# Optimization experiments

Measured on AMD Instinct MI355X. Metric: run time of the kernel, lower is better.

## Reference

```python
import math
import jax
import jax.numpy as jnp
from jax import lax
import numpy as np

D_MODEL = 2048
BATCH = 4
SEQ = 2048
DEPTH = 1
DEC_BATCH = 128
DEC_SEQ = 1

D_MIX = 2 * D_MODEL
D_A = D_MIX // 2
HA_DK = 128
HA_DV = 128
H_A = D_A // HA_DK
D_B = D_MIX - D_A
B_HEADDIM = 64
H_B = D_B // B_HEADDIM
B_NGROUPS = 8
HEADS_PER_GROUP = H_B // B_NGROUPS
B_DSTATE = 128
CONV_W = 4
CONV_DIM = D_B + 2 * B_NGROUPS * B_DSTATE
D_IN_PROJ = 4 * D_A + D_B + CONV_DIM + H_B
D_FF = 4 * D_MODEL
N_MOD = 6
CHUNK_A = 16
CHUNK_B = 64
EPS = 1e-6


def _rms(x):
    xf = x.astype(jnp.float32)
    return (xf * lax.rsqrt(jnp.mean(xf * xf, axis=-1, keepdims=True) + EPS)).astype(x.dtype)


def _pad_time(a, n_pad):
    return jnp.pad(a, [(0, 0), (0, n_pad)] + [(0, 0)] * (a.ndim - 2))


def _to_chunks(a, chunk):
    b, t = a.shape[:2]
    return jnp.moveaxis(a.reshape((b, t // chunk, chunk) + a.shape[2:]), 1, 0)


def _from_chunks(a, t):
    a = jnp.moveaxis(a, 0, 1)
    return a.reshape((a.shape[0], a.shape[1] * a.shape[2]) + a.shape[3:])[:, :t]


def hgrn2_recurrence(q, log_f, k, v, s0):
    t = q.shape[1]
    chunk = min(CHUNK_A, t)
    n_pad = (-t) % chunk
    q, log_f, k, v = [_to_chunks(_pad_time(a.astype(jnp.float32), n_pad), chunk) for a in (q, log_f, k, v)]
    causal = jnp.tril(jnp.ones((chunk, chunk), dtype=bool))

    def step(s, inp):
        qc, lfc, kc, vc = inp
        b = jnp.cumsum(lfc, axis=1)
        qg = qc * jnp.exp(b)
        kg = kc * jnp.exp(-b)
        scores = jnp.where(causal, jnp.einsum('bthk,bshk->bhts', qg, kg), 0.0)
        o = jnp.einsum('bhts,bshv->bthv', scores, vc) + jnp.einsum('bthk,bhkv->bthv', qg, s)
        b_end = b[:, -1]
        k_end = kc * jnp.exp(b_end[:, None] - b)
        s_new = jnp.exp(b_end)[..., None] * s + jnp.einsum('bshk,bshv->bhkv', k_end, vc)
        return s_new, o

    s_fin, o = lax.scan(step, s0.astype(jnp.float32), (q, log_f, k, v))
    return _from_chunks(o, t), s_fin


def ssd_recurrence(x, dt, a, b_in, c_in, h0):
    t = x.shape[1]
    chunk = min(CHUNK_B, t)
    n_pad = (-t) % chunk
    x, dt, b_in, c_in = [_to_chunks(_pad_time(u.astype(jnp.float32), n_pad), chunk) for u in (x, dt, b_in, c_in)]
    causal = jnp.tril(jnp.ones((chunk, chunk), dtype=bool))

    def step(h, inp):
        xc, dtc, bc, cc = inp
        bh = jnp.repeat(bc, HEADS_PER_GROUP, axis=2)
        ch = jnp.repeat(cc, HEADS_PER_GROUP, axis=2)
        cum = jnp.cumsum(dtc * a, axis=1)
        seg = cum[:, :, None, :] - cum[:, None, :, :]
        decay = jnp.exp(jnp.where(causal[None, :, :, None], seg, -jnp.inf))
        scores = jnp.einsum('bthn,bshn->btsh', ch, bh) * decay * dtc[:, None, :, :]
        y = (jnp.einsum('btsh,bshp->bthp', scores, xc)
             + jnp.einsum('bthn,bhpn->bthp', ch, h) * jnp.exp(cum)[..., None])
        w_end = jnp.exp(cum[:, -1:] - cum) * dtc
        h_new = (jnp.exp(cum[:, -1])[:, :, None, None] * h
                 + jnp.einsum('bshn,bshp->bhpn', bh * w_end[..., None], xc))
        return h_new, y

    h_fin, y = lax.scan(step, h0.astype(jnp.float32), (x, dt, b_in, c_in))
    return _from_chunks(y, t), h_fin


def causal_conv(u, buf, w, b):
    t = u.shape[1]
    full = jnp.concatenate([buf.astype(u.dtype), u], axis=1)
    out = b
    for i in range(CONV_W):
        out = out + full[:, i:i + t] * w[i]
    return jax.nn.silu(out), full[:, full.shape[1] - (CONV_W - 1):]


def _layer(x, c, s_hgrn, s_ssm, s_conv, w_ada, b_ada, g_pre_mix, g_post_mix, g_pre_mlp, g_post_mlp,
           w_in, lb, hgrn_norm, conv_w, conv_b, dt_bias, a_log, d_skip, ssd_norm, w_out, w_up, w_down):
    bsz, t, _ = x.shape
    mod = jnp.einsum('bd,de->be', jax.nn.silu(c), w_ada) + b_ada
    sh1, sc1, gt1, sh2, sc2, gt2 = jnp.split(mod[:, None, :], N_MOD, axis=-1)

    h = _rms(x) * g_pre_mix * (1 + sc1) + sh1
    proj = jnp.einsum('btd,de->bte', h, w_in)
    bounds = np.cumsum([D_A, D_A, D_A, D_A, D_B, CONV_DIM]).tolist()
    q, f_logit, i_in, g_out, z, xbc, dt_raw = jnp.split(proj, bounds, axis=-1)

    f = lb + (1.0 - lb) * jax.nn.sigmoid(f_logit.astype(jnp.float32))
    qa = jax.nn.silu(q).reshape(bsz, t, H_A, HA_DK)
    log_f = jnp.log(f).reshape(bsz, t, H_A, HA_DK)
    ka = (1.0 - f).reshape(bsz, t, H_A, HA_DK)
    va = i_in.reshape(bsz, t, H_A, HA_DV)
    o_a, s_hgrn_new = hgrn2_recurrence(qa, log_f, ka, va, s_hgrn)
    o_a = _rms(o_a.astype(x.dtype)).reshape(bsz, t, D_A) * hgrn_norm * jax.nn.silu(g_out)

    xbc, s_conv_new = causal_conv(xbc, s_conv, conv_w, conv_b)
    xs, b_in, c_in = jnp.split(xbc, [D_B, D_B + B_NGROUPS * B_DSTATE], axis=-1)
    xs = xs.reshape(bsz, t, H_B, B_HEADDIM)
    dt = jax.nn.softplus(dt_raw.astype(jnp.float32) + dt_bias)
    a = -jnp.exp(a_log.astype(jnp.float32))
    y, s_ssm_new = ssd_recurrence(xs, dt, a, b_in.reshape(bsz, t, B_NGROUPS, B_DSTATE),
                                  c_in.reshape(bsz, t, B_NGROUPS, B_DSTATE), s_ssm)
    y = (y.astype(x.dtype) + d_skip[:, None] * xs).reshape(bsz, t, D_B)
    yz = (y * jax.nn.silu(z)).reshape(bsz, t, B_NGROUPS, D_B // B_NGROUPS)
    o_b = _rms(yz).reshape(bsz, t, D_B) * ssd_norm

    mix = jnp.einsum('bte,ed->btd', jnp.concatenate([o_a, o_b], axis=-1), w_out)
    x = x + gt1 * (_rms(mix) * g_post_mix)

    h = _rms(x) * g_pre_mlp * (1 + sc2) + sh2
    m = jnp.einsum('btf,fd->btd', jnp.square(jax.nn.relu(jnp.einsum('btd,df->btf', h, w_up))), w_down)
    x = x + gt2 * (_rms(m) * g_post_mlp)
    return x, s_hgrn_new.astype(x.dtype), s_ssm_new.astype(x.dtype), s_conv_new


def setup_inputs(seed: int = 0) -> dict:
    key = jax.random.key(seed)
    ks = jax.random.split(key, 28)
    f32 = jnp.float32

    def nrm(k, shape, scale):
        return jax.random.normal(k, shape, f32) * scale

    dt0 = jnp.exp(jax.random.uniform(ks[18], (DEPTH, H_B), f32, math.log(1e-3), math.log(1e-1)))
    return {
        'x_prompt': nrm(ks[0], (BATCH, SEQ, D_MODEL), 1.0),
        'x_sample': nrm(ks[1], (DEC_BATCH, DEC_SEQ, D_MODEL), 1.0),
        'c_prompt': nrm(ks[2], (BATCH, D_MODEL), 1.0),
        'c_sample': nrm(ks[3], (DEC_BATCH, D_MODEL), 1.0),
        'state_hgrn': nrm(ks[4], (DEPTH, DEC_BATCH, H_A, HA_DK, HA_DV), 0.3),
        'state_ssm': nrm(ks[5], (DEPTH, DEC_BATCH, H_B, B_HEADDIM, B_DSTATE), 0.1),
        'state_conv': nrm(ks[6], (DEPTH, DEC_BATCH, CONV_W - 1, CONV_DIM), 1.0),
        'w_ada': nrm(ks[7], (DEPTH, D_MODEL, N_MOD * D_MODEL), 0.5 * D_MODEL ** -0.5),
        'b_ada': nrm(ks[8], (DEPTH, N_MOD * D_MODEL), 0.02),
        'norm_pre_mix': 1.0 + nrm(ks[9], (DEPTH, D_MODEL), 0.02),
        'norm_post_mix': 1.0 + nrm(ks[10], (DEPTH, D_MODEL), 0.02),
        'norm_pre_mlp': 1.0 + nrm(ks[11], (DEPTH, D_MODEL), 0.02),
        'norm_post_mlp': 1.0 + nrm(ks[12], (DEPTH, D_MODEL), 0.02),
        'w_in': nrm(ks[13], (DEPTH, D_MODEL, D_IN_PROJ), D_MODEL ** -0.5),
        'hgrn_lb_logits': nrm(ks[14], (DEPTH + 1, D_A), 0.1),
        'hgrn_norm': 1.0 + nrm(ks[15], (DEPTH, D_A), 0.02),
        'conv_w': nrm(ks[16], (DEPTH, CONV_W, CONV_DIM), CONV_W ** -0.5),
        'conv_b': nrm(ks[17], (DEPTH, CONV_DIM), 0.02),
        'dt_bias': dt0 + jnp.log(-jnp.expm1(-dt0)),
        'a_log': jnp.log(jax.random.uniform(ks[19], (DEPTH, H_B), f32, 1.0, 16.0)),
        'd_skip': 1.0 + nrm(ks[20], (DEPTH, H_B), 0.1),
        'ssd_norm': 1.0 + nrm(ks[21], (DEPTH, D_B), 0.02),
        'w_out': nrm(ks[22], (DEPTH, D_MIX, D_MODEL), D_MIX ** -0.5),
        'w_up': nrm(ks[23], (DEPTH, D_MODEL, D_FF), D_MODEL ** -0.5),
        'w_down': nrm(ks[24], (DEPTH, D_FF, D_MODEL), D_FF ** -0.5),
    }


def reference(x_prompt, x_sample, c_prompt, c_sample, state_hgrn, state_ssm, state_conv,
              w_ada, b_ada, norm_pre_mix, norm_post_mix, norm_pre_mlp, norm_post_mlp,
              w_in, hgrn_lb_logits, hgrn_norm, conv_w, conv_b, dt_bias, a_log, d_skip, ssd_norm,
              w_out, w_up, w_down):
    lb_all = jnp.cumsum(jax.nn.softmax(hgrn_lb_logits.astype(jnp.float32), axis=0), axis=0)
    dtp = x_prompt.dtype
    zero_hgrn = jnp.zeros((BATCH, H_A, HA_DK, HA_DV), dtp)
    zero_ssm = jnp.zeros((BATCH, H_B, B_HEADDIM, B_DSTATE), dtp)
    zero_conv = jnp.zeros((BATCH, CONV_W - 1, CONV_DIM), dtp)
    xp, xs = x_prompt, x_sample
    hp_l, sp_l, cp_l, hs_l, ss_l, cs_l = [], [], [], [], [], []
    for l in range(DEPTH):
        lp = (w_ada[l], b_ada[l], norm_pre_mix[l], norm_post_mix[l], norm_pre_mlp[l], norm_post_mlp[l],
              w_in[l], lb_all[l], hgrn_norm[l], conv_w[l], conv_b[l], dt_bias[l], a_log[l], d_skip[l],
              ssd_norm[l], w_out[l], w_up[l], w_down[l])
        xp, hp, sp, cp = _layer(xp, c_prompt, zero_hgrn, zero_ssm, zero_conv, *lp)
        xs, hs, ss, cs = _layer(xs, c_sample, state_hgrn[l], state_ssm[l], state_conv[l], *lp)
        hp_l.append(hp); sp_l.append(sp); cp_l.append(cp)
        hs_l.append(hs); ss_l.append(ss); cs_l.append(cs)
    return (xp, xs, jnp.stack(hp_l), jnp.stack(sp_l), jnp.stack(cp_l),
            jnp.stack(hs_l), jnp.stack(ss_l), jnp.stack(cs_l))
```

## Files before the change

### kernel.hip

```cpp
#include <hip/hip_runtime.h>
#include <cstdio>
#include <cstdint>

#ifndef MK_N_LAUNCHES
#define MK_N_LAUNCHES 1
#endif

namespace pg8 {
#define PG8_LAS __attribute__((address_space(3)))
typedef unsigned short bf16_t;
typedef short bf16x8 __attribute__((ext_vector_type(8)));
typedef float f32x4 __attribute__((ext_vector_type(4)));
typedef unsigned u32x4 __attribute__((ext_vector_type(4)));
constexpr int BM = 256, BK = 64, HALF = 128, HTB = HALF * BK * 2, STAGE_BYTES = 8 * HTB, NXCD = 8, WGM = 8;

__host__ __device__ __forceinline__ int lds_byte(int r, int c) { const int st = (r >> 4) * 2 + (c >> 5), rr = r & 15, cc = c & 31, ob = rr * 64 + cc * 2; return st * 1024 + (ob ^ (((ob >> 9) & 1) << 5)); }
__host__ __device__ __forceinline__ void stage_rc(int b, int& R, int& C) { const int st = b / 1024, sb = b % 1024, swz = sb ^ (((sb >> 9) & 1) << 5); R = (st >> 1) * 16 + swz / 64; C = (st & 1) * 32 + (swz % 64) / 2; }
__host__ __device__ __forceinline__ int perm32(int rho) { const int n = rho >> 4, i = rho & 15; return 8 * (i >> 2) + 4 * n + (i & 3); }

struct Unit { int pm, pn, ks; };
struct Gemm { const bf16_t* A; const bf16_t* Bt; int K, nt; };

struct FullOrder {
    int nM, nN, nwg, G, c;
// ... 206 lines not shown
constexpr size_t O_YP = 0, O_HP = 17039360, O_SP = 18087936, O_CP = 19136512, O_HS = 19185664, O_SS = 52740096, O_CS = 86294528, O_END = 87867392;

constexpr size_t MiB = 1u << 20;
constexpr size_t WS_CTL = 0, CTL_ZERO_BYTES = 1 * MiB;
constexpr size_t WS_WIN = 1 * MiB;
constexpr size_t WS_WOUT = 58 * MiB;
constexpr size_t WS_WUP = 74 * MiB;
constexpr size_t WS_WDOWN = 106 * MiB;
constexpr size_t WS_MOD = 138 * MiB;
constexpr size_t WS_HN = 145 * MiB;
constexpr size_t WS_PROJ = 178 * MiB;
constexpr size_t WS_RA = 414 * MiB;
constexpr size_t WS_SLABDT = WS_RA + 57 * MiB, WS_DTB = WS_RA + 65 * MiB;
constexpr size_t WS_RB = 481 * MiB;
constexpr size_t WS_RC = 546 * MiB;
constexpr size_t WS_END = 611 * MiB;
constexpr int CW_BAR = 4096, CW_Q = 8192;

constexpr int RING_BYTES = 131072, LDSCTL_OFF = RING_BYTES, MISC_OFF = LDSCTL_OFF + 320, LDS_BYTES = 147456;

#define GAS __attribute__((address_space(1)))
#define LAS __attribute__((address_space(3)))
typedef unsigned short bf16;
typedef unsigned v4u __attribute__((ext_vector_type(4)));
typedef unsigned v2u __attribute__((ext_vector_type(2)));
typedef float f32x4 __attribute__((ext_vector_type(4)));
typedef float f32x2 __attribute__((ext_vector_type(2)));
typedef short bf16x8 __attribute__((ext_vector_type(8)));
typedef GAS unsigned gu32;
#define RLX_AGENT __ATOMIC_RELAXED, __HIP_MEMORY_SCOPE_AGENT
#define LDS_WAIT() asm volatile("s_waitcnt lgkmcnt(0)" ::: "memory")
// ... 237 lines not shown

    if (IN(2)) REPLOOP(2) {
        PHASE_ARGS();
        { pg8::Gemm g{HN, WIN_T, D, D / 64}; pg8::FullOrder S; S.init(MP / 256, 56, G, bid);
          pg8::EpiBf16<0> E{PROJ, LDP};
          pg8::gemm_phase<pg8::EpiBf16<0>, pg8::FullOrder, PG8_ALIGN, PG8_SP2>(lds, g, S, E); }
        { pg8::Gemm g{HN, WIN_T, D, D / 64 / KS_IN}; pg8::SplitOrder S{32 * KS_IN, 56, 57 * KS_IN, 32, 3, G, bid};
          pg8::EpiSlab E{SLAB_IN, LDP, 32, SLAB_DT, MP};
          pg8::gemm_phase<pg8::EpiSlab, pg8::SplitOrder, PG8_ALIGN, PG8_SP2>(lds, g, S, E); }
    }
    SEAM(2);

    if (IN(3)) REPLOOP(3) {
        PHASE_ARGS();
        PHASE_IDS();
        const int n4 = MS * LDP / 4;
        for (int i = bid * NTHR + tid; i < n4; i += G * NTHR) {
            const int e = 4 * i, r = e / LDP, c = e - r * LDP;
            f32x4 s = (f32x4){0.f, 0.f, 0.f, 0.f};
#pragma unroll
            for (int k = 0; k < KS_IN; ++k) s += *(const f32x4*)(SLAB_IN + ((size_t)k * 128 + r) * LDP + c);
            *(GAS v2u*)(PROJ + (size_t)(MP + r) * LDP + c) = (v2u){pk2(s[0], s[1]), pk2(s[2], s[3])};
        }
        const float* dtb = AIN(I_DTB);
        for (int i = bid * NTHR + tid; i < MR * 32; i += G * NTHR) {
            const int row = i >> 5, h = i & 31; float s = 0.f;
            if (row < MP) {
#pragma unroll
                for (int k = 0; k < KS_IN; ++k) s += SLAB_DT[((size_t)k * MP + row) * 32 + h];
            } else {
#pragma unroll
                for (int k = 0; k < KS_IN; ++k) s += SLAB_IN[((size_t)k * 128 + (row - MP)) * LDP + C_DT + h];
            }
            DTB[i] = softplusf_(s + dtb[h]);
        }
    }
    SEAM(3);

    if (IN(4)) REPLOOP(4) {
        PHASE_ARGS();
        PHASE_IDS();
        const float* lbl = AIN(I_LB);
        const float* convw = AIN(I_CONVW); const float* convb = AIN(I_CONVB);
        for (int u = bid; u < 128; u += G) {
            const int r = lane & 31, lh = lane >> 5, tq = wave, kp = lane;
            const int tt = wave >> 2, ct = wave & 3;
            if (u < 64) {
                const int b = u >> 4, h = u & 15;
                LAS unsigned char* QG = lds; LAS unsigned char* KG = lds + 17408; LAS unsigned char* KGT = lds + 34816; LAS unsigned char* VT = lds + 53248; LAS unsigned char* ST = lds + 71680;
                LAS float* EC = (LAS float*)(lds + 106496); LAS float* TOT = (LAS float*)(lds + 107008);
                for (int i = tid; i < 34816 / 16; i += NTHR) ((LAS v4u*)ST)[i] = (v4u){0u, 0u, 0u, 0u};
                const int k0 = 2 * kp;
                const float lb0 = sigmoidf_(lbl[h * 128 + k0] - lbl[D + h * 128 + k0]), lb1 = sigmoidf_(lbl[h * 128 + k0 + 1] - lbl[D + h * 128 + k0 + 1]);
                const int kt = wave >> 1, vt0 = 2 * (wave & 1);
                f32x16 accS[2];
#pragma unroll
                for (int i = 0; i < 2; ++i)
#pragma unroll
                    for (int e = 0; e < 16; ++e) accS[i][e] = 0.f;
                for (int c0 = 0; c0 < 2048; c0 += 64) {
                    const size_t row0 = (size_t)b * 2048 + c0;
                    unsigned qw[8], fw[8], vw[8];
                    { const GAS char* pq = (const GAS char*)(PROJ + (row0 + 8 * tq) * LDP + h * 128);
                      int lo = 4 * kp; asm volatile("" : "+v"(lo));
#pragma unroll
                      for (int i = 0; i < 8; ++i) { qw[i] = *(const GAS unsigned*)(pq + (i * LDP + C_Q) * 2 + lo); fw[i] = *(const GAS unsigned*)(pq + (i * LDP + C_F) * 2 + lo); vw[i] = *(const GAS unsigned*)(pq + (i * LDP + C_I) * 2 + lo); } }
                    float kk[2][8], cs[2][8];
#pragma unroll
                    for (int e = 0; e < 2; ++e) { const float lb = e ? lb1 : lb0; float run = 0.f;
#pragma unroll
                        for (int i = 0; i < 8; ++i) { const float x = fmaxf(e ? bfhi(fw[i]) : bflo(fw[i]), -30.f); const float ex = __expf(-x), sg = __builtin_amdgcn_rcpf(1.f + ex);
                            const float f = lb + (1.f - lb) * sg; kk[e][i] = (1.f - lb) * ex * sg; run += __logf(f); cs[e][i] = run; }
                        TOT[tq * 128 + k0 + e] = run; }
                    __syncthreads();
#pragma unroll
                    for (int e = 0; e < 2; ++e) { float off = 0.f;
#pragma unroll
                        for (int q = 0; q < 7; ++q) off += (q < tq) ? TOT[q * 128 + k0 + e] : 0.f;
#pragma unroll
                        for (int i = 0; i < 8; ++i) cs[e][i] += off; }
                    { unsigned kgt0[4], kgt1[4];
#pragma unroll
                      for (int i = 0; i < 8; i += 2) {
                          float qg[2][2], kg[2][2];
#pragma unroll
                          for (int d = 0; d < 2; ++d)
#pragma unroll
                              for (int e = 0; e < 2; ++e) { const float bb = cs[e][i + d], eb = __expf(bb), enb = __expf(-bb); const float qv = e ? bfhi(qw[i + d]) : bflo(qw[i + d]);
                                  qg[d][e] = siluf_(qv) * eb; kg[d][e] = kk[e][i + d] * enb; }
#pragma unroll
                          for (int d = 0; d < 2; ++d) { *(LAS unsigned*)(QG + (8 * tq + i + d) * 272 + k0 * 2) = cvtpk(qg[d][0], qg[d][1]); *(LAS unsigned*)(KG + (8 * tq + i + d) * 272 + k0 * 2) = cvtpk(kg[d][0], kg[d][1]); }
                          kgt0[i >> 1] = cvtpk(kg[0][0], kg[1][0]); kgt1[i >> 1] = cvtpk(kg[0][1], kg[1][1]); }
                      *(LAS v4u*)(KGT + (k0) * 144 + 16 * tq) = (v4u){kgt0[0], kgt0[1], kgt0[2], kgt0[3]};
                      *(LAS v4u*)(KGT + (k0 + 1) * 144 + 16 * tq) = (v4u){kgt1[0], kgt1[1], kgt1[2], kgt1[3]};
                      *(LAS v4u*)(VT + (k0) * 144 + 16 * tq) = (v4u){(vw[0] & 0xffffu) | (vw[1] << 16), (vw[2] & 0xffffu) | (vw[3] << 16), (vw[4] & 0xffffu) | (vw[5] << 16), (vw[6] & 0xffffu) | (vw[7] << 16)};
                      *(LAS v4u*)(VT + (k0 + 1) * 144 + 16 * tq) = (v4u){(vw[0] >> 16) | (vw[1] & 0xffff0000u), (vw[2] >> 16) | (vw[3] & 0xffff0000u), (vw[4] >> 16) | (vw[5] & 0xffff0000u), (vw[6] >> 16) | (vw[7] & 0xffff0000u)};
                      if (tq == 7) { EC[k0] = __expf(cs[0][7]); EC[k0 + 1] = __expf(cs[1][7]); } }
                    __syncthreads();
                    { f32x16 Xd, Xf, O;
#pragma unroll
                      for (int e = 0; e < 16; ++e) { Xd[e] = 0.f; Xf[e] = 0.f; O[e] = 0.f; }
#pragma unroll
                      for (int ks = 0; ks < 8; ++ks) { const bf16x8 bq = frag16(QG, 32 * tt + r, 272, 32 * ks + 16 * lh), ad = frag16(KG, 32 * tt + r, 272, 32 * ks + 16 * lh);
                          Xd = MFMA32(ad, bq, Xd);
                          if (tt) { const bf16x8 af = frag16(KG, r, 272, 32 * ks + 16 * lh); Xf = MFMA32(af, bq, Xf); } }
#pragma unroll
                      for (int e = 0; e < 16; ++e) Xd[e] = (crow16(e, lh) <= r) ? Xd[e] : 0.f;
#pragma unroll
                      for (int st = 0; st < 2; ++st) { const bf16x8 xs = pack8(Xd, st); const bf16x8 bv = fragperm(VT, 32 * ct + r, 144, 32 * tt + 16 * st + 4 * lh); O = MFMA32(xs, bv, O); }
                      if (tt) {
#pragma unroll
                          for (int st = 0; st < 2; ++st) { const bf16x8 xs = pack8(Xf, st); const bf16x8 bv = fragperm(VT, 32 * ct + r, 144, 16 * st + 4 * lh); O = MFMA32(xs, bv, O); } }
#pragma unroll
// ... 4 lines not shown
                      for (int e = 0; e < 16; ++e) *(GAS float*)(op + ((e & 3) + 8 * (e >> 2)) * D * 4 + lo) = O[e]; }
#pragma unroll
                    for (int i = 0; i < 2; ++i) {
#pragma unroll
                        for (int st = 0; st < 4; ++st) { const bf16x8 a = frag16(KGT, 32 * kt + r, 144, 32 * st + 16 * lh), bv = frag16(VT, 32 * (vt0 + i) + r, 144, 32 * st + 16 * lh); accS[i] = MFMA32(a, bv, accS[i]); }
#pragma unroll
                        for (int q = 0; q < 4; ++q) { const f32x4 e4 = *(const LAS f32x4*)(EC + 32 * kt + 8 * q + 4 * lh);
#pragma unroll
                            for (int j = 0; j < 4; ++j) accS[i][4 * q + j] *= e4[j]; } }
                    __syncthreads();
#pragma unroll
                    for (int i = 0; i < 2; ++i)
#pragma unroll
                        for (int q = 0; q < 4; ++q) *(LAS v2u*)(ST + (32 * (vt0 + i) + r) * 272 + (32 * kt + 8 * q + 4 * lh) * 2) = (v2u){cvtpk(accS[i][4 * q], accS[i][4 * q + 1]), cvtpk(accS[i][4 * q + 2], accS[i][4 * q + 3])};
                }
#pragma unroll
                for (int i = 0; i < 2; ++i)
#pragma unroll
                    for (int e = 0; e < 16; ++e) out[O_HP + ((size_t)(b * 16 + h) * 128 + 32 * kt + crow16(e, lh)) * 128 + 32 * (vt0 + i) + r] = accS[i][e];
                __syncthreads();
            } else {
                const int uu = u - 64, b = uu >> 4, hp = uu & 15, h0 = 2 * hp, g = hp >> 1;
                LAS unsigned char* Cm = lds; LAS unsigned char* Bm = lds + 17408; LAS unsigned char* BmT = lds + 34816; LAS unsigned char* xT = lds + 53248; LAS unsigned char* xwT = lds + 71680; LAS unsigned char* Hb = lds + 90112;
                LAS float* CUM = (LAS float*)(lds + 124928); LAS float* DTv = (LAS float*)(lds + 125440); LAS float* WSv = (LAS float*)(lds + 125952); LAS float* ET = (LAS float*)(lds + 126464); LAS float* ECs = (LAS float*)(lds + 126976);
                for (int i = tid; i < 34816 / 16; i += NTHR) ((LAS v4u*)Hb)[i] = (v4u){0u, 0u, 0u, 0u};
                const int colx = h0 * 64 + 2 * kp, colb = 2048 + g * 128 + 2 * kp, colc = 3072 + g * 128 + 2 * kp;
                float wx[2][4], wb[2][4], wc[2][4], bx[2], bb_[2], bc[2];
#pragma unroll
                for (int e = 0; e < 2; ++e) {
#pragma unroll
                    for (int j = 0; j < 4; ++j) { wx[e][j] = convw[j * 4096 + colx + e]; wb[e][j] = convw[j * 4096 + colb + e]; wc[e][j] = convw[j * 4096 + colc + e]; }
                    bx[e] = convb[colx + e]; bb_[e] = convb[colb + e]; bc[e] = convb[colc + e]; }
                const int hh = ct >> 1, pt = ct & 1;
                const float a_w = -__expf(AIN(I_ALOG)[h0 + (wave & 1)]);
                const float dsk = AIN(I_DSKIP)[h0 + hh];
                const int nt = wave >> 1, hs_ = wave & 1;
                f32x16 accH[2];
#pragma unroll
                for (int i = 0; i < 2; ++i)
#pragma unroll
                    for (int e = 0; e < 16; ++e) accH[i][e] = 0.f;
                for (int c0 = 0; c0 < 2048; c0 += 64) {
                    const size_t row0 = (size_t)b * 2048 + c0;
                    if (wave < 2) { const float dt = DTB[(row0 + lane) * 32 + h0 + wave]; float cum = dt * a_w;
#pragma unroll
                        for (int o = 1; o < 64; o <<= 1) { const float up = __shfl_up(cum, o); if (lane >= o) cum += up; }
                        const float tot = __shfl(cum, 63);
                        CUM[wave * 64 + lane] = cum; DTv[wave * 64 + lane] = dt; WSv[wave * 64 + lane] = __expf(tot - cum) * dt; ET[wave * 64 + lane] = __expf(cum);
                        if (lane == 0) ECs[wave] = __expf(tot); }
                    float xv[2][8];
                    { unsigned ux[11], ub[11], uc[11];
                      const int tb = c0 + 8 * tq - 3;
                      int lo = 4 * kp; asm volatile("" : "+v"(lo));
#pragma unroll
                      for (int j = 0; j < 11; ++j) { const bool ok = (tb + j) >= 0; const GAS char* pr = (const GAS char*)(PROJ + ((size_t)b * 2048 + (ok ? tb + j : 0)) * LDP + C_X);
                          ux[j] = *(const GAS unsigned*)(pr + (h0 * 64) * 2 + lo); ub[j] = *(const GAS unsigned*)(pr + (2048 + g * 128) * 2 + lo); uc[j] = *(const GAS unsigned*)(pr + (3072 + g * 128) * 2 + lo);
                          if (!ok) { ux[j] = 0u; ub[j] = 0u; uc[j] = 0u; } }
                      unsigned bt0[4], bt1[4], xt0[4], xt1[4];
#pragma unroll
                      for (int i = 0; i < 8; i += 2) {
                          float vb[2][2], vc[2][2];
#pragma unroll
                          for (int d = 0; d < 2; ++d)
#pragma unroll
                              for (int e = 0; e < 2; ++e) {
                                  float sx = bx[e], sb = bb_[e], sc = bc[e];
#pragma unroll
                                  for (int j = 0; j < 4; ++j) { sx += wx[e][j] * (e ? bfhi(ux[i + d + j]) : bflo(ux[i + d + j])); sb += wb[e][j] * (e ? bfhi(ub[i + d + j]) : bflo(ub[i + d + j])); sc += wc[e][j] * (e ? bfhi(uc[i + d + j]) : bflo(uc[i + d + j])); }
                                  xv[e][i + d] = siluf_(sx); vb[d][e] = siluf_(sb); vc[d][e] = siluf_(sc); }
#pragma unroll
                          for (int d = 0; d < 2; ++d) { *(LAS unsigned*)(Bm + (8 * tq + i + d) * 272 + 4 * kp) = cvtpk(vb[d][0], vb[d][1]); *(LAS unsigned*)(Cm + (8 * tq + i + d) * 272 + 4 * kp) = cvtpk(vc[d][0], vc[d][1]); }
                          bt0[i >> 1] = cvtpk(vb[0][0], vb[1][0]); bt1[i >> 1] = cvtpk(vb[0][1], vb[1][1]);
                          xt0[i >> 1] = cvtpk(xv[0][i], xv[0][i + 1]); xt1[i >> 1] = cvtpk(xv[1][i], xv[1][i + 1]); }
                      *(LAS v4u*)(BmT + (2 * kp) * 144 + 16 * tq) = (v4u){bt0[0], bt0[1], bt0[2], bt0[3]};
                      *(LAS v4u*)(BmT + (2 * kp + 1) * 144 + 16 * tq) = (v4u){bt1[0], bt1[1], bt1[2], bt1[3]};
                      *(LAS v4u*)(xT + (2 * kp) * 144 + 16 * tq) = (v4u){xt0[0], xt0[1], xt0[2], xt0[3]};
                      *(LAS v4u*)(xT + (2 * kp + 1) * 144 + 16 * tq) = (v4u){xt1[0], xt1[1], xt1[2], xt1[3]}; }
                    __syncthreads();
                    { const int hx = kp >> 5;
                      const f32x4 w0 = *(const LAS f32x4*)(WSv + hx * 64 + 8 * tq), w1 = *(const LAS f32x4*)(WSv + hx * 64 + 8 * tq + 4);
                      const float wv[8] = {w0[0], w0[1], w0[2], w0[3], w1[0], w1[1], w1[2], w1[3]};
                      unsigned a0[4], a1[4];
#pragma unroll
                      for (int i = 0; i < 8; i += 2) { a0[i >> 1] = cvtpk(xv[0][i] * wv[i], xv[0][i + 1] * wv[i + 1]); a1[i >> 1] = cvtpk(xv[1][i] * wv[i], xv[1][i + 1] * wv[i + 1]); }
                      *(LAS v4u*)(xwT + (2 * kp) * 144 + 16 * tq) = (v4u){a0[0], a0[1], a0[2], a0[3]};
                      *(LAS v4u*)(xwT + (2 * kp + 1) * 144 + 16 * tq) = (v4u){a1[0], a1[1], a1[2], a1[3]}; }
                    __syncthreads();
                    { f32x16 Xd, Xf, Y, Yi;
#pragma unroll
                      for (int e = 0; e < 16; ++e) { Xd[e] = 0.f; Xf[e] = 0.f; Y[e] = 0.f; Yi[e] = 0.f; }
#pragma unroll
                      for (int ks = 0; ks < 8; ++ks) { const bf16x8 bq = frag16(Cm, 32 * tt + r, 272, 32 * ks + 16 * lh), ad = frag16(Bm, 32 * tt + r, 272, 32 * ks + 16 * lh);
                          Xd = MFMA32(ad, bq, Xd);
                          if (tt) { const bf16x8 af = frag16(Bm, r, 272, 32 * ks + 16 * lh); Xf = MFMA32(af, bq, Xf); } }
                      const float cum_t = CUM[hh * 64 + 32 * tt + r];
#pragma unroll
                      for (int q = 0; q < 4; ++q) { const f32x4 c4 = *(const LAS f32x4*)(CUM + hh * 64 + 32 * tt + 8 * q + 4 * lh), d4 = *(const LAS f32x4*)(DTv + hh * 64 + 32 * tt + 8 * q + 4 * lh);
#pragma unroll
                          for (int j = 0; j < 4; ++j) { const int e = 4 * q + j; const float dec = __expf(fminf(cum_t - c4[j], 0.f)) * d4[j]; Xd[e] = (crow16(e, lh) <= r) ? Xd[e] * dec : 0.f; } }
#pragma unroll
                      for (int st = 0; st < 2; ++st) { const bf16x8 xs = pack8(Xd, st); const bf16x8 bv = fragperm(xT, hh * 64 + 32 * pt + r, 144, 32 * tt + 16 * st + 4 * lh); Y = MFMA32(xs, bv, Y); }
                      if (tt) {
// ... 14 lines not shown
#pragma unroll
                          for (int j = 0; j < 4; ++j) { const int e = 4 * q + j; *(GAS float*)(yp + (j + 8 * q) * D * 4 + lo) = Y[e] + e4[j] * Yi[e] + dsk * x4[j]; } } }
                    { const float ec = ECs[hs_];
#pragma unroll
                      for (int i = 0; i < 2; ++i) {
#pragma unroll
                          for (int e = 0; e < 16; ++e) accH[i][e] *= ec;
#pragma unroll
                          for (int st = 0; st < 4; ++st) { const bf16x8 a = frag16(BmT, 32 * nt + r, 144, 32 * st + 16 * lh), bv = frag16(xwT, hs_ * 64 + 32 * i + r, 144, 32 * st + 16 * lh); accH[i] = MFMA32(a, bv, accH[i]); } } }
                    __syncthreads();
#pragma unroll
                    for (int i = 0; i < 2; ++i)
#pragma unroll
                        for (int q = 0; q < 4; ++q) *(LAS v2u*)(Hb + (hs_ * 64 + 32 * i + r) * 272 + (32 * nt + 8 * q + 4 * lh) * 2) = (v2u){cvtpk(accH[i][4 * q], accH[i][4 * q + 1]), cvtpk(accH[i][4 * q + 2], accH[i][4 * q + 3])};
                }
#pragma unroll
                for (int i = 0; i < 2; ++i)
#pragma unroll
                    for (int q = 0; q < 4; ++q) *(f32x4*)(out + O_SP + ((size_t)(b * 32 + h0 + hs_) * 64 + 32 * i + r) * 128 + 32 * nt + 8 * q + 4 * lh) = (f32x4){accH[i][4 * q], accH[i][4 * q + 1], accH[i][4 * q + 2], accH[i][4 * q + 3]};
                __syncthreads();
            }
        }
        const int NU = 512 + 2048 + 1024 + 12 + 384;
        for (;;) {
            if (tid == 0) MISC[0] = 512u + __hip_atomic_fetch_add((unsigned*)(ctl + CW_Q + 64 * P4REP), 1u, __ATOMIC_RELAXED, __HIP_MEMORY_SCOPE_AGENT);
            __syncthreads();
            const int u = (int)MISC[0];
            __syncthreads();
            if (u >= NU) break;
            if (u < 512) {
// ... 248 lines not shown
```

Before: 1.707 ms.

## Precompute prompt gates, conv and dt scans in phase 3; prefetch chunks in recurrence

The per-chunk elementwise work for the prompt recurrences now runs as a wide parallel pass in phase 3. That work covers the HGRN2 gate cumsums and q/k gating (written back into PROJ), the causal depthwise conv with SiLU (written into a new XBC buffer), and the dt softplus, cumsum and decay scans (into scratch arrays). The serial chunk loops in phase 4 then only load precomputed values into LDS, and they prefetch the next chunk's global data into registers while the current chunk's MFMA work runs. This removes transcendental and conv arithmetic from the latency-bound recurrence loop and removes one barrier per chunk, at the cost of extra global traffic, a larger workspace, and higher register pressure from the prefetch.

After: 1.654 ms. 3.1% less time.

```diff
diff --git a/kernel.hip b/kernel.hip
--- a/kernel.hip
+++ b/kernel.hip
@@ -244,7 +244,9 @@
 constexpr size_t WS_SLABDT = WS_RA + 57 * MiB, WS_DTB = WS_RA + 65 * MiB;
 constexpr size_t WS_RB = 481 * MiB;
 constexpr size_t WS_RC = 546 * MiB;
-constexpr size_t WS_END = 611 * MiB;
+constexpr size_t WS_XBC = 611 * MiB;
+constexpr size_t WS_END = 675 * MiB;
+constexpr size_t WS_SCCUM = WS_HN, WS_SCDT = WS_HN + 1 * MiB, WS_SCWS = WS_HN + 2 * MiB, WS_SCET = WS_HN + 3 * MiB, WS_SCEC = WS_HN + 4 * MiB, WS_ECB = WS_HN + 5 * MiB;
 constexpr int CW_BAR = 4096, CW_Q = 8192;
 
 constexpr int RING_BYTES = 131072, LDSCTL_OFF = RING_BYTES, MISC_OFF = LDSCTL_OFF + 320, LDS_BYTES = 147456;
@@ -512,26 +514,91 @@
     if (IN(3)) REPLOOP(3) {
         PHASE_ARGS();
         PHASE_IDS();
-        const int n4 = MS * LDP / 4;
-        for (int i = bid * NTHR + tid; i < n4; i += G * NTHR) {
-            const int e = 4 * i, r = e / LDP, c = e - r * LDP;
-            f32x4 s = (f32x4){0.f, 0.f, 0.f, 0.f};
-#pragma unroll
-            for (int k = 0; k < KS_IN; ++k) s += *(const f32x4*)(SLAB_IN + ((size_t)k * 128 + r) * LDP + c);
-            *(GAS v2u*)(PROJ + (size_t)(MP + r) * LDP + c) = (v2u){pk2(s[0], s[1]), pk2(s[2], s[3])};
-        }
-        const float* dtb = AIN(I_DTB);
-        for (int i = bid * NTHR + tid; i < MR * 32; i += G * NTHR) {
-            const int row = i >> 5, h = i & 31; float s = 0.f;
-            if (row < MP) {
-#pragma unroll
-                for (int k = 0; k < KS_IN; ++k) s += SLAB_DT[((size_t)k * MP + row) * 32 + h];
-            } else {
-#pragma unroll
-                for (int k = 0; k < KS_IN; ++k) s += SLAB_IN[((size_t)k * 128 + (row - MP)) * LDP + C_DT + h];
-            }
-            DTB[i] = softplusf_(s + dtb[h]);
-        }
+        float* SC_CUM = (float*)(ws + WS_SCCUM); float* SC_DT = (float*)(ws + WS_SCDT); float* SC_WS = (float*)(ws + WS_SCWS); float* SC_ET = (float*)(ws + WS_SCET); float* SC_EC = (float*)(ws + WS_SCEC); float* ECB = (float*)(ws + WS_ECB);
+        bf16* XBC = (bf16*)(ws + WS_XBC);
+        const int kp = lane, tq = wave;
+        { const int n4 = MS * LDP / 4;
+          for (int i = bid * NTHR + tid; i < n4; i += G * NTHR) {
+              const int e = 4 * i, r = e / LDP, c = e - r * LDP;
+              f32x4 sum = (f32x4){0.f, 0.f, 0.f, 0.f};
+#pragma unroll
+              for (int k = 0; k < KS_IN; ++k) sum += *(const f32x4*)(SLAB_IN + ((size_t)k * 128 + r) * LDP + c);
+              *(GAS v2u*)(PROJ + (size_t)(MP + r) * LDP + c) = (v2u){pk2(sum[0], sum[1]), pk2(sum[2], sum[3])};
+          }
+          const float* dtb = AIN(I_DTB);
+          for (int i = bid * NTHR + tid; i < MS * 32; i += G * NTHR) {
+              const int row = i >> 5, h = i & 31; float sum = 0.f;
+#pragma unroll
+              for (int k = 0; k < KS_IN; ++k) sum += SLAB_IN[((size_t)k * 128 + row) * LDP + C_DT + h];
+              DTB[MP * 32 + i] = softplusf_(sum + dtb[h]);
+          } }
+        { const float* lbl = AIN(I_LB); const int k0 = 2 * kp; int par = 0;
+          for (int j = bid; j < 2048; j += G, par ^= 1) {
+              const int cidx = j >> 4, h = j & 15; const size_t row0 = (size_t)cidx * 64;
+              LAS float* TOT = Lf + par * 1024;
+              const float lb0 = sigmoidf_(lbl[h * 128 + k0] - lbl[D + h * 128 + k0]), lb1 = sigmoidf_(lbl[h * 128 + k0 + 1] - lbl[D + h * 128 + k0 + 1]);
+              GAS char* pq = (GAS char*)(PROJ + (row0 + 8 * tq) * LDP + h * 128);
+              int lo = 4 * kp; asm volatile("" : "+v"(lo));
+              unsigned qw[8], fw[8];
+#pragma unroll
+              for (int i = 0; i < 8; ++i) { qw[i] = *(const GAS unsigned*)(pq + (i * LDP + C_Q) * 2 + lo); fw[i] = *(const GAS unsigned*)(pq + (i * LDP + C_F) * 2 + lo); }
+              float kk[2][8], cs[2][8];
+#pragma unroll
+              for (int e = 0; e < 2; ++e) { const float lb = e ? lb1 : lb0; float run = 0.f;
+#pragma unroll
+                  for (int i = 0; i < 8; ++i) { const float x = fmaxf(e ? bfhi(fw[i]) : bflo(fw[i]), -30.f); const float ex = __expf(-x), sg = __builtin_amdgcn_rcpf(1.f + ex);
+                      const float f = lb + (1.f - lb) * sg; kk[e][i] = (1.f - lb) * ex * sg; run += __logf(f); cs[e][i] = run; }
+                  TOT[tq * 128 + k0 + e] = run; }
+              __syncthreads();
+#pragma unroll
+              for (int e = 0; e < 2; ++e) { float off = 0.f;
+#pragma unroll
+                  for (int q = 0; q < 7; ++q) off += (q < tq) ? TOT[q * 128 + k0 + e] : 0.f;
+#pragma unroll
+                  for (int i = 0; i < 8; ++i) cs[e][i] += off; }
+#pragma unroll
+              for (int i = 0; i < 8; ++i) { float qg[2], kg[2];
+#pragma unroll
+                  for (int e = 0; e < 2; ++e) { const float bb = cs[e][i], eb = __expf(bb), enb = __expf(-bb); const float qv = e ? bfhi(qw[i]) : bflo(qw[i]); qg[e] = siluf_(qv) * eb; kg[e] = kk[e][i] * enb; }
+                  *(GAS unsigned*)(pq + (i * LDP + C_Q) * 2 + lo) = cvtpk(qg[0], qg[1]); *(GAS unsigned*)(pq + (i * LDP + C_F) * 2 + lo) = cvtpk(kg[0], kg[1]); }
+              if (tq == 7) *(f32x2*)(ECB + (size_t)cidx * 2048 + h * 128 + k0) = (f32x2){__expf(cs[0][7]), __expf(cs[1][7])};
+          } }
+        { const float* convw = AIN(I_CONVW); const float* convb = AIN(I_CONVB);
+          for (int j = bid; j < 4096; j += G) {
+              const int cidx = j >> 5, cg = j & 31, col0 = cg * 128 + 2 * kp;
+              float w[2][4], cb[2];
+#pragma unroll
+              for (int e = 0; e < 2; ++e) { cb[e] = convb[col0 + e];
+#pragma unroll
+                  for (int q = 0; q < 4; ++q) w[e][q] = convw[q * 4096 + col0 + e]; }
+              const int tb = (cidx & 31) * 64 + 8 * tq - 3;
+              int lo = 4 * kp; asm volatile("" : "+v"(lo));
+              unsigned ux[11];
+#pragma unroll
+              for (int q = 0; q < 11; ++q) { const bool ok = (tb + q) >= 0; const GAS char* pr = (const GAS char*)(PROJ + ((size_t)cidx * 64 + 8 * tq - 3 + (ok ? q : 3)) * LDP + C_X + cg * 128);
+                  ux[q] = *(const GAS unsigned*)(pr + lo); if (!ok) ux[q] = 0u; }
+              GAS char* po = (GAS char*)(XBC + ((size_t)cidx * 64 + 8 * tq) * 4096 + cg * 128);
+#pragma unroll
+              for (int i = 0; i < 8; ++i) { float o[2];
+#pragma unroll
+                  for (int e = 0; e < 2; ++e) { float a = cb[e];
+#pragma unroll
+                      for (int q = 0; q < 4; ++q) a += w[e][q] * (e ? bfhi(ux[i + q]) : bflo(ux[i + q]));
+                      o[e] = siluf_(a); }
+                  *(GAS unsigned*)(po + i * 4096 * 2 + lo) = cvtpk(o[0], o[1]); }
+          } }
+        { const float* dtb = AIN(I_DTB); const float* alog = AIN(I_ALOG);
+          for (int j = gw; j < 4096; j += NGW) {
+              const int cidx = j >> 5, h = j & 31; const size_t row = (size_t)cidx * 64 + lane; float sum = 0.f;
+#pragma unroll
+              for (int k = 0; k < KS_IN; ++k) sum += SLAB_DT[((size_t)k * MP + row) * 32 + h];
+              const float dt = softplusf_(sum + dtb[h]); float cum = dt * -__expf(alog[h]);
+#pragma unroll
+              for (int o = 1; o < 64; o <<= 1) { const float up = __shfl_up(cum, o); if (lane >= o) cum += up; }
+              const float tot = __shfl(cum, 63);
+              SC_CUM[(size_t)j * 64 + lane] = cum; SC_DT[(size_t)j * 64 + lane] = dt; SC_WS[(size_t)j * 64 + lane] = __expf(tot - cum) * dt; SC_ET[(size_t)j * 64 + lane] = __expf(cum);
+              if (lane == 0) SC_EC[j] = __expf(tot);
+          } }
     }
     SEAM(3);
 
@@ -540,61 +607,40 @@
         PHASE_IDS();
         const float* lbl = AIN(I_LB);
         const float* convw = AIN(I_CONVW); const float* convb = AIN(I_CONVB);
+        const float* SC_CUM = (const float*)(ws + WS_SCCUM); const float* SC_DT = (const float*)(ws + WS_SCDT); const float* SC_WS = (const float*)(ws + WS_SCWS); const float* SC_ET = (const float*)(ws + WS_SCET); const float* SC_EC = (const float*)(ws + WS_SCEC); const float* ECB = (const float*)(ws + WS_ECB);
+        const bf16* XBC = (const bf16*)(ws + WS_XBC);
+        for (int rp_ = 0, nrp_ = probe_nrep(PROBE_PHASE == 40 ? PROBE_REPS : 1); rp_ < nrp_; ++rp_)
         for (int u = bid; u < 128; u += G) {
             const int r = lane & 31, lh = lane >> 5, tq = wave, kp = lane;
             const int tt = wave >> 2, ct = wave & 3;
             if (u < 64) {
                 const int b = u >> 4, h = u & 15;
                 LAS unsigned char* QG = lds; LAS unsigned char* KG = lds + 17408; LAS unsigned char* KGT = lds + 34816; LAS unsigned char* VT = lds + 53248; LAS unsigned char* ST = lds + 71680;
-                LAS float* EC = (LAS float*)(lds + 106496); LAS float* TOT = (LAS float*)(lds + 107008);
+                LAS float* EC = (LAS float*)(lds + 106496);
                 for (int i = tid; i < 34816 / 16; i += NTHR) ((LAS v4u*)ST)[i] = (v4u){0u, 0u, 0u, 0u};
                 const int k0 = 2 * kp;
-                const float lb0 = sigmoidf_(lbl[h * 128 + k0] - lbl[D + h * 128 + k0]), lb1 = sigmoidf_(lbl[h * 128 + k0 + 1] - lbl[D + h * 128 + k0 + 1]);
                 const int kt = wave >> 1, vt0 = 2 * (wave & 1);
                 f32x16 accS[2];
 #pragma unroll
                 for (int i = 0; i < 2; ++i)
 #pragma unroll
                     for (int e = 0; e < 16; ++e) accS[i][e] = 0.f;
+                unsigned qw[8], kw[8], vw[8]; f32x2 ecw = (f32x2){0.f, 0.f};
+#define HG_LOAD(c0_) do { const GAS char* pq_ = (const GAS char*)(PROJ + ((size_t)b * 2048 + (c0_) + 8 * tq) * LDP + h * 128); int lo_ = 4 * kp; asm volatile("" : "+v"(lo_)); \
+                    _Pragma("unroll") for (int i = 0; i < 8; ++i) { qw[i] = *(const GAS unsigned*)(pq_ + (i * LDP + C_Q) * 2 + lo_); kw[i] = *(const GAS unsigned*)(pq_ + (i * LDP + C_F) * 2 + lo_); vw[i] = *(const GAS unsigned*)(pq_ + (i * LDP + C_I) * 2 + lo_); } \
+                    if (wave == 0) ecw = *(const f32x2*)(ECB + ((size_t)b * 32 + ((c0_) >> 6)) * 2048 + h * 128 + k0); } while (0)
+                HG_LOAD(0);
                 for (int c0 = 0; c0 < 2048; c0 += 64) {
                     const size_t row0 = (size_t)b * 2048 + c0;
-                    unsigned qw[8], fw[8], vw[8];
-                    { const GAS char* pq = (const GAS char*)(PROJ + (row0 + 8 * tq) * LDP + h * 128);
-                      int lo = 4 * kp; asm volatile("" : "+v"(lo));
-#pragma unroll
-                      for (int i = 0; i < 8; ++i) { qw[i] = *(const GAS unsigned*)(pq + (i * LDP + C_Q) * 2 + lo); fw[i] = *(const GAS unsigned*)(pq + (i * LDP + C_F) * 2 + lo); vw[i] = *(const GAS unsigned*)(pq + (i * LDP + C_I) * 2 + lo); } }
-                    float kk[2][8], cs[2][8];
-#pragma unroll
-                    for (int e = 0; e < 2; ++e) { const float lb = e ? lb1 : lb0; float run = 0.f;
-#pragma unroll
-                        for (int i = 0; i < 8; ++i) { const float x = fmaxf(e ? bfhi(fw[i]) : bflo(fw[i]), -30.f); const float ex = __expf(-x), sg = __builtin_amdgcn_rcpf(1.f + ex);
-                            const float f = lb + (1.f - lb) * sg; kk[e][i] = (1.f - lb) * ex * sg; run += __logf(f); cs[e][i] = run; }
-                        TOT[tq * 128 + k0 + e] = run; }
+#pragma unroll
+                    for (int i = 0; i < 8; ++i) { *(LAS unsigned*)(QG + (8 * tq + i) * 272 + 4 * kp) = qw[i]; *(LAS unsigned*)(KG + (8 * tq + i) * 272 + 4 * kp) = kw[i]; }
+                    *(LAS v4u*)(KGT + (k0) * 144 + 16 * tq) = (v4u){(kw[0] & 0xffffu) | (kw[1] << 16), (kw[2] & 0xffffu) | (kw[3] << 16), (kw[4] & 0xffffu) | (kw[5] << 16), (kw[6] & 0xffffu) | (kw[7] << 16)};
+                    *(LAS v4u*)(KGT + (k0 + 1) * 144 + 16 * tq) = (v4u){(kw[0] >> 16) | (kw[1] & 0xffff0000u), (kw[2] >> 16) | (kw[3] & 0xffff0000u), (kw[4] >> 16) | (kw[5] & 0xffff0000u), (kw[6] >> 16) | (kw[7] & 0xffff0000u)};
+                    *(LAS v4u*)(VT + (k0) * 144 + 16 * tq) = (v4u){(vw[0] & 0xffffu) | (vw[1] << 16), (vw[2] & 0xffffu) | (vw[3] << 16), (vw[4] & 0xffffu) | (vw[5] << 16), (vw[6] & 0xffffu) | (vw[7] << 16)};
+                    *(LAS v4u*)(VT + (k0 + 1) * 144 + 16 * tq) = (v4u){(vw[0] >> 16) | (vw[1] & 0xffff0000u), (vw[2] >> 16) | (vw[3] & 0xffff0000u), (vw[4] >> 16) | (vw[5] & 0xffff0000u), (vw[6] >> 16) | (vw[7] & 0xffff0000u)};
+                    if (wave == 0) *(LAS f32x2*)(EC + k0) = ecw;
                     __syncthreads();
-#pragma unroll
-                    for (int e = 0; e < 2; ++e) { float off = 0.f;
-#pragma unroll
-                        for (int q = 0; q < 7; ++q) off += (q < tq) ? TOT[q * 128 + k0 + e] : 0.f;
-#pragma unroll
-                        for (int i = 0; i < 8; ++i) cs[e][i] += off; }
-                    { unsigned kgt0[4], kgt1[4];
-#pragma unroll
-                      for (int i = 0; i < 8; i += 2) {
-                          float qg[2][2], kg[2][2];
-#pragma unroll
-                          for (int d = 0; d < 2; ++d)
-#pragma unroll
-                              for (int e = 0; e < 2; ++e) { const float bb = cs[e][i + d], eb = __expf(bb), enb = __expf(-bb); const float qv = e ? bfhi(qw[i + d]) : bflo(qw[i + d]);
-                                  qg[d][e] = siluf_(qv) * eb; kg[d][e] = kk[e][i + d] * enb; }
-#pragma unroll
-                          for (int d = 0; d < 2; ++d) { *(LAS unsigned*)(QG + (8 * tq + i + d) * 272 + k0 * 2) = cvtpk(qg[d][0], qg[d][1]); *(LAS unsigned*)(KG + (8 * tq + i + d) * 272 + k0 * 2) = cvtpk(kg[d][0], kg[d][1]); }
-                          kgt0[i >> 1] = cvtpk(kg[0][0], kg[1][0]); kgt1[i >> 1] = cvtpk(kg[0][1], kg[1][1]); }
-                      *(LAS v4u*)(KGT + (k0) * 144 + 16 * tq) = (v4u){kgt0[0], kgt0[1], kgt0[2], kgt0[3]};
-                      *(LAS v4u*)(KGT + (k0 + 1) * 144 + 16 * tq) = (v4u){kgt1[0], kgt1[1], kgt1[2], kgt1[3]};
-                      *(LAS v4u*)(VT + (k0) * 144 + 16 * tq) = (v4u){(vw[0] & 0xffffu) | (vw[1] << 16), (vw[2] & 0xffffu) | (vw[3] << 16), (vw[4] & 0xffffu) | (vw[5] << 16), (vw[6] & 0xffffu) | (vw[7] << 16)};
-                      *(LAS v4u*)(VT + (k0 + 1) * 144 + 16 * tq) = (v4u){(vw[0] >> 16) | (vw[1] & 0xffff0000u), (vw[2] >> 16) | (vw[3] & 0xffff0000u), (vw[4] >> 16) | (vw[5] & 0xffff0000u), (vw[6] >> 16) | (vw[7] & 0xffff0000u)};
-                      if (tq == 7) { EC[k0] = __expf(cs[0][7]); EC[k0 + 1] = __expf(cs[1][7]); } }
-                    __syncthreads();
+                    if (c0 + 64 < 2048) HG_LOAD(c0 + 64);
                     { f32x16 Xd, Xf, O;
 #pragma unroll
                       for (int e = 0; e < 16; ++e) { Xd[e] = 0.f; Xf[e] = 0.f; O[e] = 0.f; }
@@ -629,6 +675,7 @@
 #pragma unroll
                         for (int q = 0; q < 4; ++q) *(LAS v2u*)(ST + (32 * (vt0 + i) + r) * 272 + (32 * kt + 8 * q + 4 * lh) * 2) = (v2u){cvtpk(accS[i][4 * q], accS[i][4 * q + 1]), cvtpk(accS[i][4 * q + 2], accS[i][4 * q + 3])};
                 }
+#undef HG_LOAD
 #pragma unroll
                 for (int i = 0; i < 2; ++i)
 #pragma unroll
@@ -637,17 +684,9 @@
             } else {
                 const int uu = u - 64, b = uu >> 4, hp = uu & 15, h0 = 2 * hp, g = hp >> 1;
                 LAS unsigned char* Cm = lds; LAS unsigned char* Bm = lds + 17408; LAS unsigned char* BmT = lds + 34816; LAS unsigned char* xT = lds + 53248; LAS unsigned char* xwT = lds + 71680; LAS unsigned char* Hb = lds + 90112;
-                LAS float* CUM = (LAS float*)(lds + 124928); LAS float* DTv = (LAS float*)(lds + 125440); LAS float* WSv = (LAS float*)(lds + 125952); LAS float* ET = (LAS float*)(lds + 126464); LAS float* ECs = (LAS float*)(lds + 126976);
+                LAS float* CUM = (LAS float*)(lds + 124928); LAS float* DTv = (LAS float*)(lds + 125440); LAS float* ET = (LAS float*)(lds + 126464); LAS float* ECs = (LAS float*)(lds + 126976);
                 for (int i = tid; i < 34816 / 16; i += NTHR) ((LAS v4u*)Hb)[i] = (v4u){0u, 0u, 0u, 0u};
-                const int colx = h0 * 64 + 2 * kp, colb = 2048 + g * 128 + 2 * kp, colc = 3072 + g * 128 + 2 * kp;
-                float wx[2][4], wb[2][4], wc[2][4], bx[2], bb_[2], bc[2];
-#pragma unroll
-                for (int e = 0; e < 2; ++e) {
-#pragma unroll
-                    for (int j = 0; j < 4; ++j) { wx[e][j] = convw[j * 4096 + colx + e]; wb[e][j] = convw[j * 4096 + colb + e]; wc[e][j] = convw[j * 4096 + colc + e]; }
-                    bx[e] = convb[colx + e]; bb_[e] = convb[colb + e]; bc[e] = convb[colc + e]; }
-                const int hh = ct >> 1, pt = ct & 1;
-                const float a_w = -__expf(AIN(I_ALOG)[h0 + (wave & 1)]);
+                const int hh = ct >> 1, pt = ct & 1, hx = kp >> 5;
                 const float dsk = AIN(I_DSKIP)[h0 + hh];
                 const int nt = wave >> 1, hs_ = wave & 1;
                 f32x16 accH[2];
@@ -655,52 +694,29 @@
                 for (int i = 0; i < 2; ++i)
 #pragma unroll
                     for (int e = 0; e < 16; ++e) accH[i][e] = 0.f;
+                unsigned cw[8], bw[8], xw[8]; f32x4 wsa = (f32x4){0.f, 0.f, 0.f, 0.f}, wsb = wsa; float cumv = 0.f, dtv_ = 0.f, etv = 0.f, ecv = 0.f;
+#define SS_LOAD(c0_) do { const GAS char* px_ = (const GAS char*)(XBC + ((size_t)b * 2048 + (c0_) + 8 * tq) * 4096); int lo_ = 4 * kp; asm volatile("" : "+v"(lo_)); const int cj_ = (b * 32 + ((c0_) >> 6)) * 32 + h0; \
+                    _Pragma("unroll") for (int i = 0; i < 8; ++i) { xw[i] = *(const GAS unsigned*)(px_ + (i * 4096 + h0 * 64) * 2 + lo_); bw[i] = *(const GAS unsigned*)(px_ + (i * 4096 + 2048 + g * 128) * 2 + lo_); cw[i] = *(const GAS unsigned*)(px_ + (i * 4096 + 3072 + g * 128) * 2 + lo_); } \
+                    wsa = *(const f32x4*)(SC_WS + (size_t)(cj_ + hx) * 64 + 8 * tq); wsb = *(const f32x4*)(SC_WS + (size_t)(cj_ + hx) * 64 + 8 * tq + 4); \
+                    if (wave < 2) { cumv = SC_CUM[(size_t)(cj_ + wave) * 64 + lane]; dtv_ = SC_DT[(size_t)(cj_ + wave) * 64 + lane]; etv = SC_ET[(size_t)(cj_ + wave) * 64 + lane]; ecv = SC_EC[cj_ + wave]; } } while (0)
+                SS_LOAD(0);
                 for (int c0 = 0; c0 < 2048; c0 += 64) {
                     const size_t row0 = (size_t)b * 2048 + c0;
-                    if (wave < 2) { const float dt = DTB[(row0 + lane) * 32 + h0 + wave]; float cum = dt * a_w;
-#pragma unroll
-                        for (int o = 1; o < 64; o <<= 1) { const float up = __shfl_up(cum, o); if (lane >= o) cum += up; }
-                        const float tot = __shfl(cum, 63);
-                        CUM[wave * 64 + lane] = cum; DTv[wave * 64 + lane] = dt; WSv[wave * 64 + lane] = __expf(tot - cum) * dt; ET[wave * 64 + lane] = __expf(cum);
-                        if (lane == 0) ECs[wave] = __expf(tot); }
-                    float xv[2][8];
-                    { unsigned ux[11], ub[11], uc[11];
-                      const int tb = c0 + 8 * tq - 3;
-                      int lo = 4 * kp; asm volatile("" : "+v"(lo));
-#pragma unroll
-                      for (int j = 0; j < 11; ++j) { const bool ok = (tb + j) >= 0; const GAS char* pr = (const GAS char*)(PROJ + ((size_t)b * 2048 + (ok ? tb + j : 0)) * LDP + C_X);
-                          ux[j] = *(const GAS unsigned*)(pr + (h0 * 64) * 2 + lo); ub[j] = *(const GAS unsigned*)(pr + (2048 + g * 128) * 2 + lo); uc[j] = *(const GAS unsigned*)(pr + (3072 + g * 128) * 2 + lo);
-                          if (!ok) { ux[j] = 0u; ub[j] = 0u; uc[j] = 0u; } }
-                      unsigned bt0[4], bt1[4], xt0[4], xt1[4];
-#pragma unroll
-                      for (int i = 0; i < 8; i += 2) {
-                          float vb[2][2], vc[2][2];
-#pragma unroll
-                          for (int d = 0; d < 2; ++d)
-#pragma unroll
-                              for (int e = 0; e < 2; ++e) {
-                                  float sx = bx[e], sb = bb_[e], sc = bc[e];
-#pragma unroll
-                                  for (int j = 0; j < 4; ++j) { sx += wx[e][j] * (e ? bfhi(ux[i + d + j]) : bflo(ux[i + d + j])); sb += wb[e][j] * (e ? bfhi(ub[i + d + j]) : bflo(ub[i + d + j])); sc += wc[e][j] * (e ? bfhi(uc[i + d + j]) : bflo(uc[i + d + j])); }
-                                  xv[e][i + d] = siluf_(sx); vb[d][e] = siluf_(sb); vc[d][e] = siluf_(sc); }
-#pragma unroll
-                          for (int d = 0; d < 2; ++d) { *(LAS unsigned*)(Bm + (8 * tq + i + d) * 272 + 4 * kp) = cvtpk(vb[d][0], vb[d][1]); *(LAS unsigned*)(Cm + (8 * tq + i + d) * 272 + 4 * kp) = cvtpk(vc[d][0], vc[d][1]); }
-                          bt0[i >> 1] = cvtpk(vb[0][0], vb[1][0]); bt1[i >> 1] = cvtpk(vb[0][1], vb[1][1]);
-                          xt0[i >> 1] = cvtpk(xv[0][i], xv[0][i + 1]); xt1[i >> 1] = cvtpk(xv[1][i], xv[1][i + 1]); }
-                      *(LAS v4u*)(BmT + (2 * kp) * 144 + 16 * tq) = (v4u){bt0[0], bt0[1], bt0[2], bt0[3]};
-                      *(LAS v4u*)(BmT + (2 * kp + 1) * 144 + 16 * tq) = (v4u){bt1[0], bt1[1], bt1[2], bt1[3]};
-                      *(LAS v4u*)(xT + (2 * kp) * 144 + 16 * tq) = (v4u){xt0[0], xt0[1], xt0[2], xt0[3]};
-                      *(LAS v4u*)(xT + (2 * kp + 1) * 144 + 16 * tq) = (v4u){xt1[0], xt1[1], xt1[2], xt1[3]}; }
-                    __syncthreads();
-                    { const int hx = kp >> 5;
-                      const f32x4 w0 = *(const LAS f32x4*)(WSv + hx * 64 + 8 * tq), w1 = *(const LAS f32x4*)(WSv + hx * 64 + 8 * tq + 4);
-                      const float wv[8] = {w0[0], w0[1], w0[2], w0[3], w1[0], w1[1], w1[2], w1[3]};
+#pragma unroll
+                    for (int i = 0; i < 8; ++i) { *(LAS unsigned*)(Bm + (8 * tq + i) * 272 + 4 * kp) = bw[i]; *(LAS unsigned*)(Cm + (8 * tq + i) * 272 + 4 * kp) = cw[i]; }
+                    *(LAS v4u*)(BmT + (2 * kp) * 144 + 16 * tq) = (v4u){(bw[0] & 0xffffu) | (bw[1] << 16), (bw[2] & 0xffffu) | (bw[3] << 16), (bw[4] & 0xffffu) | (bw[5] << 16), (bw[6] & 0xffffu) | (bw[7] << 16)};
+                    *(LAS v4u*)(BmT + (2 * kp + 1) * 144 + 16 * tq) = (v4u){(bw[0] >> 16) | (bw[1] & 0xffff0000u), (bw[2] >> 16) | (bw[3] & 0xffff0000u), (bw[4] >> 16) | (bw[5] & 0xffff0000u), (bw[6] >> 16) | (bw[7] & 0xffff0000u)};
+                    *(LAS v4u*)(xT + (2 * kp) * 144 + 16 * tq) = (v4u){(xw[0] & 0xffffu) | (xw[1] << 16), (xw[2] & 0xffffu) | (xw[3] << 16), (xw[4] & 0xffffu) | (xw[5] << 16), (xw[6] & 0xffffu) | (xw[7] << 16)};
+                    *(LAS v4u*)(xT + (2 * kp + 1) * 144 + 16 * tq) = (v4u){(xw[0] >> 16) | (xw[1] & 0xffff0000u), (xw[2] >> 16) | (xw[3] & 0xffff0000u), (xw[4] >> 16) | (xw[5] & 0xffff0000u), (xw[6] >> 16) | (xw[7] & 0xffff0000u)};
+                    { const float wv[8] = {wsa[0], wsa[1], wsa[2], wsa[3], wsb[0], wsb[1], wsb[2], wsb[3]};
                       unsigned a0[4], a1[4];
 #pragma unroll
-                      for (int i = 0; i < 8; i += 2) { a0[i >> 1] = cvtpk(xv[0][i] * wv[i], xv[0][i + 1] * wv[i + 1]); a1[i >> 1] = cvtpk(xv[1][i] * wv[i], xv[1][i + 1] * wv[i + 1]); }
+                      for (int i = 0; i < 8; i += 2) { a0[i >> 1] = cvtpk(bflo(xw[i]) * wv[i], bflo(xw[i + 1]) * wv[i + 1]); a1[i >> 1] = cvtpk(bfhi(xw[i]) * wv[i], bfhi(xw[i + 1]) * wv[i + 1]); }
                       *(LAS v4u*)(xwT + (2 * kp) * 144 + 16 * tq) = (v4u){a0[0], a0[1], a0[2], a0[3]};
                       *(LAS v4u*)(xwT + (2 * kp + 1) * 144 + 16 * tq) = (v4u){a1[0], a1[1], a1[2], a1[3]}; }
+                    if (wave < 2) { CUM[wave * 64 + lane] = cumv; DTv[wave * 64 + lane] = dtv_; ET[wave * 64 + lane] = etv; if (lane == 0) ECs[wave] = ecv; }
                     __syncthreads();
+                    if (c0 + 64 < 2048) SS_LOAD(c0 + 64);
                     { f32x16 Xd, Xf, Y, Yi;
 #pragma unroll
                       for (int e = 0; e < 16; ++e) { Xd[e] = 0.f; Xf[e] = 0.f; Y[e] = 0.f; Yi[e] = 0.f; }
@@ -745,6 +761,7 @@
 #pragma unroll
                         for (int q = 0; q < 4; ++q) *(LAS v2u*)(Hb + (hs_ * 64 + 32 * i + r) * 272 + (32 * nt + 8 * q + 4 * lh) * 2) = (v2u){cvtpk(accH[i][4 * q], accH[i][4 * q + 1]), cvtpk(accH[i][4 * q + 2], accH[i][4 * q + 3])};
                 }
+#undef SS_LOAD
 #pragma unroll
                 for (int i = 0; i < 2; ++i)
 #pragma unroll
```
